# Kernel tuning notes

Hardware: AMD Instinct MI355X
Metric: run time of the kernel (lower is better)

The kernel has to match this reference:

```python
import jax, jax.numpy as jnp
from jax import lax
import numpy as np

D_MODEL = 1024
BATCH = 2
SEQ = 8192
DEPTH = 2
DEC_BATCH = 8
DEC_SEQ = 4096

GRID_W = 64
NA_HEAD_DIM = 32
NA_HEADS = D_MODEL // NA_HEAD_DIM
NA_ROWS = 8
NA_COLS = 16
NA_Q_COLS = 16
NA_K_COLS = NA_Q_COLS + NA_COLS
RWKV_HEAD_DIM = 64
RWKV_HEADS = D_MODEL // RWKV_HEAD_DIM
DECAY_LORA = 64
ICLR_LORA = 64
GATE_LORA = 160
GN_EPS = 64e-5
D_FF = 2816
N_EXPERTS = 8
TOP_K = 2
D_EXPERT = 3584
LN_EPS = 1e-5
N_EVEN = (DEPTH + 1) // 2
N_ODD = DEPTH // 2
ALPHA = (2 * DEPTH) ** 0.25
BETA = (8 * DEPTH) ** -0.25


def layer_norm(x, g, b):
    xf = x.astype(jnp.float32)
    xc = xf - jnp.mean(xf, axis=-1, keepdims=True)
    var = jnp.mean(xc * xc, axis=-1, keepdims=True)
    return (xc * lax.rsqrt(var + LN_EPS) * g.astype(jnp.float32) + b.astype(jnp.float32)).astype(x.dtype)


def _na_column_layout():
    n_cb = GRID_W // NA_Q_COLS
    q_cols = np.arange(GRID_W).reshape(n_cb, NA_Q_COLS)
    q_start = np.clip(q_cols - NA_COLS // 2, 0, GRID_W - NA_COLS)
    blk_start = np.clip(np.arange(n_cb) * NA_Q_COLS - NA_COLS // 2, 0, GRID_W - NA_K_COLS)
    key_cols = blk_start[:, None] + np.arange(NA_K_COLS)
    kc = key_cols[:, None, :]
    valid = (kc >= q_start[..., None]) & (kc < q_start[..., None] + NA_COLS)
    dc_idx = np.clip(kc - q_cols[..., None] + NA_COLS - 1, 0, 2 * NA_COLS - 2)
    return key_cols, valid, dc_idx


def neighbourhood_attention(x, w_qkv, rpb, w_o):
    b, l, d = x.shape
    rows = l // GRID_W
    kr = min(NA_ROWS, rows)
    n_cb = GRID_W // NA_Q_COLS
    key_cols, valid, dc_idx = _na_column_layout()
    qkv = jnp.einsum('bld,de->ble', x, w_qkv).reshape(b, rows, GRID_W, 3, NA_HEADS, NA_HEAD_DIM)
    q = qkv[:, :, :, 0] * (NA_HEAD_DIM ** -0.5)
    k = qkv[:, :, :, 1]
    v = qkv[:, :, :, 2]
    mask = np.broadcast_to(valid[:, :, None, :], (n_cb, NA_Q_COLS, kr, NA_K_COLS)).reshape(n_cb, NA_Q_COLS, kr * NA_K_COLS)

    def row_block(r):
        rs = jnp.clip(r - kr // 2, 0, rows - kr)
        q_r = lax.dynamic_index_in_dim(q, r, axis=1, keepdims=False).reshape(b, n_cb, NA_Q_COLS, NA_HEADS, NA_HEAD_DIM)

        def gather(t):
            t_r = lax.dynamic_slice_in_dim(t, rs, kr, axis=1)[:, :, key_cols]
            return jnp.moveaxis(t_r, 2, 1).reshape(b, n_cb, kr * NA_K_COLS, NA_HEADS, NA_HEAD_DIM)

        k_blk = gather(k)
        v_blk = gather(v)
        dr_idx = rs + jnp.arange(kr) - r + NA_ROWS - 1
        bias = rpb[:, dr_idx][:, :, dc_idx]
        bias = jnp.transpose(bias, (0, 2, 3, 1, 4)).reshape(NA_HEADS, n_cb, NA_Q_COLS, kr * NA_K_COLS)
        s = jnp.einsum('bcqhd,bckhd->bhcqk', q_r, k_blk).astype(jnp.float32) + bias.astype(jnp.float32)
        s = jnp.where(mask, s, -jnp.inf)
        p = jax.nn.softmax(s, axis=-1).astype(v.dtype)
        o = jnp.einsum('bhcqk,bckhd->bcqhd', p, v_blk)
        return o.reshape(b, GRID_W, d)

    out = lax.map(row_block, jnp.arange(rows))
    out = jnp.moveaxis(out, 0, 1).reshape(b, l, d)
    return jnp.einsum('bld,de->ble', out, w_o)


def _delta_rule_scan(r, w, k, v, a, bb, reverse):
    def step(S, inp):
        r_t, w_t, k_t, v_t, a_t, b_t = inp
        sa = jnp.einsum('bhvk,bhk->bhv', S, a_t)
        S = S * w_t[:, :, None, :] + sa[..., None] * b_t[:, :, None, :] + v_t[..., None] * k_t[:, :, None, :]
        return S, jnp.einsum('bhvk,bhk->bhv', S, r_t)
    s0 = jnp.zeros(r.shape[1:3] + (RWKV_HEAD_DIM, RWKV_HEAD_DIM), jnp.float32)
    _, y = lax.scan(step, s0, (r, w, k, v, a, bb), reverse=reverse)
    return jnp.moveaxis(y, 0, 1)


def rwkv7_bidirectional(x, mu, w_rkv, w0, w1, w2, a0, a1, a2, g1, g2, k_k, k_a, r_k, lnx_g, lnx_b, w_o):
    b, l, d = x.shape
    f32 = jnp.float32
    xp = jnp.pad(x, ((0, 0), (1, 1), (0, 0)))
    xx = 0.5 * (xp[:, :-2] + xp[:, 2:]) - x
    mix = lambda i: x + xx * mu[i]
    r, k, v = jnp.einsum('nbld,nde->nble', jnp.stack([mix(0), mix(2), mix(3)]), w_rkv)
    wl = w0[:, None, None, :] + jnp.einsum('zblr,zrd->zbld', jnp.tanh(jnp.einsum('bld,zdr->zblr', mix(1), w1)), w2)
    decay = jnp.exp(-jnp.exp(-jax.nn.softplus(-wl.astype(f32)) - 0.5))
    a = jax.nn.sigmoid((a0[:, None, None, :] + jnp.einsum('zblr,zrd->zbld', jnp.einsum('bld,zdr->zblr', mix(4), a1), a2)).astype(f32))
    g = jnp.einsum('blr,rd->bld', jax.nn.sigmoid(jnp.einsum('bld,dr->blr', mix(5), g1)), g2)
    heads = lambda t: t.reshape(t.shape[:-1] + (RWKV_HEADS, RWKV_HEAD_DIM))
    rf, kf, vf = heads(r.astype(f32)), heads(k.astype(f32)), heads(v.astype(f32))
    kk = heads(k.astype(f32) * k_k.astype(f32))
    kk = kk / jnp.maximum(jnp.sqrt(jnp.sum(kk * kk, axis=-1, keepdims=True)), 1e-12)
    a_h = heads(a)
    k_dir = kf[None] * (1.0 + (a_h - 1.0) * heads(k_a.astype(f32)))
    bb = kk[None] * a_h
    decay = heads(decay)
    tm = lambda t: jnp.moveaxis(t, 1, 0)
    r_t, v_t, na_t = tm(rf), tm(vf), tm(-kk)
    y_f = _delta_rule_scan(r_t, tm(decay[0]), tm(k_dir[0]), v_t, na_t, tm(bb[0]), reverse=False)
    y_b = _delta_rule_scan(r_t, tm(decay[1]), tm(k_dir[1]), v_t, na_t, tm(bb[1]), reverse=True)
    y = y_f + y_b
    yc = y - jnp.mean(y, axis=-1, keepdims=True)
    yn = (yc * lax.rsqrt(jnp.mean(yc * yc, axis=-1, keepdims=True) + GN_EPS)).reshape(b, l, d)
    yn = yn * lnx_g.astype(f32) + lnx_b.astype(f32)
    bonus = (jnp.sum(rf * (k_dir[0] + k_dir[1]) * r_k.astype(f32), axis=-1, keepdims=True) * vf).reshape(b, l, d)
    out = ((yn + bonus) * g.astype(f32)).astype(x.dtype)
    return jnp.einsum('bld,de->ble', out, w_o)


def swiglu(x, w_gate, w_up, w_down):
    h = jax.nn.silu(jnp.einsum('bld,df->blf', x, w_gate)) * jnp.einsum('bld,df->blf', x, w_up)
    return jnp.einsum('blf,fd->bld', h, w_down)


def moe_swiglu(x, w_router, b_router, w_gate, w_up, w_down):
    logits = jnp.einsum('bld,de->ble', x, w_router).astype(jnp.float32) + b_router.astype(jnp.float32)
    top_v, top_i = lax.top_k(logits, TOP_K)
    gates = jax.nn.softmax(top_v, axis=-1)
    combine = jnp.sum(jax.nn.one_hot(top_i, N_EXPERTS, dtype=jnp.float32) * gates[..., None], axis=-2).astype(x.dtype)
    out = jnp.zeros_like(x)
    for e in range(N_EXPERTS):
        out = out + combine[..., e:e + 1] * swiglu(x, w_gate[e], w_up[e], w_down[e])
    return out


def encoder_trunk(x, na_w_qkv, na_rpb, na_w_o, ffn_w_gate, ffn_w_up, ffn_w_down,
                  rwkv_mu, rwkv_w_rkv, rwkv_w0, rwkv_w1, rwkv_w2, rwkv_a0, rwkv_a1, rwkv_a2,
                  rwkv_g1, rwkv_g2, rwkv_k_k, rwkv_k_a, rwkv_r_k, rwkv_lnx_g, rwkv_lnx_b, rwkv_w_o,
                  moe_w_router, moe_b_router, moe_w_gate, moe_w_up, moe_w_down,
                  ln_mix_g, ln_mix_b, ln_ffn_g, ln_ffn_b):
    for i in range(DEPTH):
        j = i // 2
        if i % 2 == 0:
            h = neighbourhood_attention(x, na_w_qkv[j], na_rpb[j], na_w_o[j])
        else:
            h = rwkv7_bidirectional(x, rwkv_mu[j], rwkv_w_rkv[j], rwkv_w0[j], rwkv_w1[j], rwkv_w2[j],
                                    rwkv_a0[j], rwkv_a1[j], rwkv_a2[j], rwkv_g1[j], rwkv_g2[j],
                                    rwkv_k_k[j], rwkv_k_a[j], rwkv_r_k[j], rwkv_lnx_g[j], rwkv_lnx_b[j], rwkv_w_o[j])
        x = layer_norm(ALPHA * x + h, ln_mix_g[i], ln_mix_b[i])
        if i % 2 == 0:
            f = swiglu(x, ffn_w_gate[j], ffn_w_up[j], ffn_w_down[j])
        else:
            f = moe_swiglu(x, moe_w_router[j], moe_b_router[j], moe_w_gate[j], moe_w_up[j], moe_w_down[j])
        x = layer_norm(ALPHA * x + f, ln_ffn_g[i], ln_ffn_b[i])
    return x


def setup_inputs(seed: int = 0) -> dict:
    key = jax.random.key(seed)
    ks = iter(jax.random.split(key, 64))
    nrm = lambda shape, scale: jax.random.normal(next(ks), shape, jnp.float32) * scale
    D = D_MODEL
    s = D ** -0.5
    inp = {}
    inp['x_prompt'] = nrm((BATCH, SEQ, D), 1.0)
    inp['x_sample'] = nrm((DEC_BATCH, DEC_SEQ, D), 1.0)
    inp['na_w_qkv'] = jnp.concatenate([nrm((N_EVEN, D, D), s), nrm((N_EVEN, D, D), s), nrm((N_EVEN, D, D), s * BETA)], axis=-1)
    inp['na_rpb'] = nrm((N_EVEN, NA_HEADS, 2 * NA_ROWS - 1, 2 * NA_COLS - 1), 0.02)
    inp['na_w_o'] = nrm((N_EVEN, D, D), s * BETA)
    inp['ffn_w_gate'] = nrm((N_EVEN, D, D_FF), s * BETA)
    inp['ffn_w_up'] = nrm((N_EVEN, D, D_FF), s * BETA)
    inp['ffn_w_down'] = nrm((N_EVEN, D_FF, D), D_FF ** -0.5 * BETA)
    inp['rwkv_mu'] = jax.random.uniform(next(ks), (N_ODD, 6, D), jnp.float32)
    inp['rwkv_w_rkv'] = jnp.stack([nrm((N_ODD, D, D), s), nrm((N_ODD, D, D), s), nrm((N_ODD, D, D), s * BETA)], axis=1)
    inp['rwkv_w0'] = jnp.linspace(-6.0, -1.0, D, dtype=jnp.float32) + 0.5 + nrm((N_ODD, 2, D), 0.1)
    inp['rwkv_w1'] = nrm((N_ODD, 2, D, DECAY_LORA), s)
    inp['rwkv_w2'] = nrm((N_ODD, 2, DECAY_LORA, D), 0.1 * DECAY_LORA ** -0.5)
    inp['rwkv_a0'] = nrm((N_ODD, 2, D), 0.1)
    inp['rwkv_a1'] = nrm((N_ODD, 2, D, ICLR_LORA), s)
    inp['rwkv_a2'] = nrm((N_ODD, 2, ICLR_LORA, D), 0.1 * ICLR_LORA ** -0.5)
    inp['rwkv_g1'] = nrm((N_ODD, D, GATE_LORA), s)
    inp['rwkv_g2'] = nrm((N_ODD, GATE_LORA, D), GATE_LORA ** -0.5)
    inp['rwkv_k_k'] = 0.85 + nrm((N_ODD, D), 0.02)
    inp['rwkv_k_a'] = 1.0 + nrm((N_ODD, D), 0.02)
    inp['rwkv_r_k'] = nrm((N_ODD, RWKV_HEADS, RWKV_HEAD_DIM), 0.1)
    inp['rwkv_lnx_g'] = 1.0 + nrm((N_ODD, D), 0.02)
    inp['rwkv_lnx_b'] = nrm((N_ODD, D), 0.02)
    inp['rwkv_w_o'] = nrm((N_ODD, D, D), s * BETA)
    inp['moe_w_router'] = nrm((N_ODD, D, N_EXPERTS), s)
    inp['moe_b_router'] = nrm((N_ODD, N_EXPERTS), 0.01)
    inp['moe_w_gate'] = nrm((N_ODD, N_EXPERTS, D, D_EXPERT), s * BETA)
    inp['moe_w_up'] = nrm((N_ODD, N_EXPERTS, D, D_EXPERT), s * BETA)
    inp['moe_w_down'] = nrm((N_ODD, N_EXPERTS, D_EXPERT, D), D_EXPERT ** -0.5 * BETA)
    inp['ln_mix_g'] = 1.0 + nrm((DEPTH, D), 0.02)
    inp['ln_mix_b'] = nrm((DEPTH, D), 0.02)
    inp['ln_ffn_g'] = 1.0 + nrm((DEPTH, D), 0.02)
    inp['ln_ffn_b'] = nrm((DEPTH, D), 0.02)
    return inp
# ... rest of the reference not shown
```

## Files before the change

### kernel.hip

```cpp
#include <hip/hip_runtime.h>
#include <hip/hip_cooperative_groups.h>
#include <cstdio>
namespace cg = cooperative_groups;

#define LAS __attribute__((address_space(3)))
typedef unsigned short bf16_t;
typedef short bf16x8 __attribute__((ext_vector_type(8)));
typedef float f32x4 __attribute__((ext_vector_type(4)));
typedef float f32x16 __attribute__((ext_vector_type(16)));
typedef unsigned u32x4 __attribute__((ext_vector_type(4)));
typedef unsigned u32x2 __attribute__((ext_vector_type(2)));

constexpr int T = 49152, D = 1024;
constexpr float ALPHA = 1.41421356237309515f;
constexpr size_t SZ = (size_t)T * 1024 * 2;
constexpr size_t OFF_WRT = 0;
constexpr size_t OFF_W2T = OFF_WRT + 14680064;
constexpr size_t OFF_G2T = OFF_W2T + 524288;
constexpr size_t OFF_RWOT = OFF_G2T + 524288;
constexpr size_t OFF_CNT = OFF_RWOT + 2097152;
constexpr size_t OFF_TOKE = OFF_CNT + 256;
constexpr size_t OFF_TOKG = OFF_TOKE + 393216;
constexpr size_t OFF_TOKP = OFF_TOKG + 393216;
constexpr size_t OFF_ROWL = OFF_TOKP + 393216;
// ... 418 lines not shown
}

__device__ __forceinline__ void ln_row2(const float* y0, const float* y1, const float* g, const float* b, int lane, f32x4 (&o0)[4], f32x4 (&o1)[4]) {
  f32x4 v[4], u[4]; float s0 = 0.f, s1 = 0.f;
#pragma unroll
  for (int k = 0; k < 4; ++k) { v[k] = *(const f32x4*)(y0 + k * 256 + lane * 4); u[k] = *(const f32x4*)(y1 + k * 256 + lane * 4); }
#pragma unroll
  for (int k = 0; k < 4; ++k) { s0 += v[k][0] + v[k][1] + v[k][2] + v[k][3]; s1 += u[k][0] + u[k][1] + u[k][2] + u[k][3]; }
  const float m0 = wave_sum(s0) * (1.f / 1024.f), m1 = wave_sum(s1) * (1.f / 1024.f); float q0 = 0.f, q1 = 0.f;
#pragma unroll
  for (int k = 0; k < 4; ++k) { v[k] = v[k] - m0; u[k] = u[k] - m1; q0 += v[k][0] * v[k][0] + v[k][1] * v[k][1] + v[k][2] * v[k][2] + v[k][3] * v[k][3]; q1 += u[k][0] * u[k][0] + u[k][1] * u[k][1] + u[k][2] * u[k][2] + u[k][3] * u[k][3]; }
  const float r0 = rsqrtf(wave_sum(q0) * (1.f / 1024.f) + 1e-5f), r1 = rsqrtf(wave_sum(q1) * (1.f / 1024.f) + 1e-5f);
#pragma unroll
  for (int k = 0; k < 4; ++k) { const f32x4 gg = *(const f32x4*)(g + k * 256 + lane * 4), bb = *(const f32x4*)(b + k * 256 + lane * 4); o0[k] = v[k] * r0 * gg + bb; o1[k] = u[k] * r1 * gg + bb; }
}

__device__ __forceinline__ void attn_phase(const bf16_t* __restrict__ QK, const bf16_t* __restrict__ VT, const float* __restrict__ EB, bf16_t* __restrict__ O) {
  const int tid = tid_(), lane = tid & 63, qi = lane & 15, g = lane >> 4;
  const int nw = gridDim.x * 8, w0 = blockIdx.x * 8 + (tid >> 6);
  const int krho = ((qi >> 2) * 8) + (qi & 3);
  int cur_combo = -1; f32x4 bias[8][2];
  for (int u = w0; u < 768 * 4 * 32; u += nw) {
    const int combo = u & 127, h = u & 31, c = (u >> 5) & 3, R = u >> 7;
    const float* eb = EB + (size_t)combo * (15 * 512) + lane * 8;
    if (combo != cur_combo) { cur_combo = combo;
#pragma unroll
      for (int i = 0; i < 8; ++i) { bias[i][0] = *(const f32x4*)(eb + (3 + i) * 512); bias[i][1] = *(const f32x4*)(eb + (3 + i) * 512 + 4); } }
    int seq_row0, rows; if (R < 256) { seq_row0 = R & ~127; rows = 128; } else { seq_row0 = 256 + ((R - 256) & ~63); rows = 64; }
    const int r = R - seq_row0; int rs = r - 4; rs = rs < 0 ? 0 : rs; rs = rs > rows - 8 ? rows - 8 : rs;
    const int blk = (c == 0) ? 0 : (c == 1) ? 8 : (c == 2) ? 24 : 32;
    const int qcol = 16 * c + qi;
    const bf16x8 qf = *(const bf16x8*)(QK + ((size_t)(R * 32 + h) * 64 + qcol) * 32 + g * 8);
    f32x4 s[8][2];
    const bf16_t* kbase = QK + (size_t)T * 1024 + ((size_t)((seq_row0 + rs) * 32 + h) * 64 + blk + krho) * 32 + g * 8;
#pragma unroll
    for (int i = 0; i < 8; ++i)
#pragma unroll
      for (int hh = 0; hh < 2; ++hh) {
        const bf16x8 kf = *(const bf16x8*)(kbase + (size_t)i * 65536 + hh * 128);
        s[i][hh] = __builtin_amdgcn_mfma_f32_16x16x32_bf16(kf, qf, (f32x4){0.f, 0.f, 0.f, 0.f}, 0, 0, 0);
      }
    if (rs - r == -4) {
#pragma unroll
      for (int i = 0; i < 8; ++i) { s[i][0] = s[i][0] + bias[i][0]; s[i][1] = s[i][1] + bias[i][1]; }
    } else {
      const float* ebr = eb + (rs - r + 7) * 512;
#pragma unroll
      for (int i = 0; i < 8; ++i) { s[i][0] = s[i][0] + *(const f32x4*)(ebr + i * 512); s[i][1] = s[i][1] + *(const f32x4*)(ebr + i * 512 + 4); }
    }
    float mx = -3.0e38f;
#pragma unroll
    for (int i = 0; i < 8; ++i)
#pragma unroll
      for (int hh = 0; hh < 2; ++hh) mx = fmaxf(fmaxf(mx, fmaxf(s[i][hh][0], s[i][hh][1])), fmaxf(s[i][hh][2], s[i][hh][3]));
    mx = fmaxf(mx, __shfl_xor(mx, 16)); mx = fmaxf(mx, __shfl_xor(mx, 32));
    float sum = 0.f;
#pragma unroll
    for (int i = 0; i < 8; ++i)
#pragma unroll
      for (int hh = 0; hh < 2; ++hh)
#pragma unroll
        for (int j = 0; j < 4; ++j) { const float e = __expf(s[i][hh][j] - mx); s[i][hh][j] = e; sum += e; }
    sum += __shfl_xor(sum, 16); sum += __shfl_xor(sum, 32);
    f32x4 o0 = {0.f, 0.f, 0.f, 0.f}, o1 = {0.f, 0.f, 0.f, 0.f};
#pragma unroll
    for (int i = 0; i < 8; ++i) {
      const u32x4 pu = pack8(s[i][0], s[i][1]); const bf16x8 pf = __builtin_bit_cast(bf16x8, pu);
      const bf16_t* vb = VT + (size_t)(seq_row0 + rs + i) * 65536 + (size_t)((h * 8 + (blk >> 3) + g) * 32 + qi) * 8;
      const bf16x8 v0 = *(const bf16x8*)vb, v1 = *(const bf16x8*)(vb + 16 * 8);
      o0 = __builtin_amdgcn_mfma_f32_16x16x32_bf16(v0, pf, o0, 0, 0, 0);
      o1 = __builtin_amdgcn_mfma_f32_16x16x32_bf16(v1, pf, o1, 0, 0, 0);
    }
    const float inv = 1.f / sum;
    bf16_t* op = O + (size_t)(R * 64 + qcol) * 1024 + h * 32 + g * 4;
    u32x2 a, b; a[0] = cvt_pk_bf16(o0[0] * inv, o0[1] * inv); a[1] = cvt_pk_bf16(o0[2] * inv, o0[3] * inv); b[0] = cvt_pk_bf16(o1[0] * inv, o1[1] * inv); b[1] = cvt_pk_bf16(o1[2] * inv, o1[3] * inv);
    *(u32x2*)op = a; *(u32x2*)(op + 16) = b;
  }
}

constexpr int SC_WD = 0, SC_AA = 2048, SC_KD = 4096, SC_BB = 6144, SC_NA = 8192, SC_RR = 10240, SC_VV = 12288, SC_YO = 14336;
typedef float f32x2 __attribute__((ext_vector_type(2)));
#define LO2(v) __builtin_shufflevector(v, v, 0, 1)
#define HI2(v) __builtin_shufflevector(v, v, 2, 3)
template <int NR> __device__ __forceinline__ void scan_steps(LAS float* L, int z, int vrow, int ko, f32x2 (&St)[2][4]) {
  const int sstep = z ? -64 : 64; const LAS float* bp = L + ko * 8 + (z ? 31 * 64 : 0);
  const LAS float* vp = L + SC_VV + vrow + (z ? 31 * 64 : 0); LAS float* yp = L + SC_YO + vrow + (z ? 31 * 64 : 0);
  f32x4 c[10]; float cv[NR];
  c[0] = *(const LAS f32x4*)(bp + SC_NA); c[1] = *(const LAS f32x4*)(bp + SC_NA + 4); c[2] = *(const LAS f32x4*)(bp + SC_WD); c[3] = *(const LAS f32x4*)(bp + SC_WD + 4);
  c[4] = *(const LAS f32x4*)(bp + SC_BB); c[5] = *(const LAS f32x4*)(bp + SC_BB + 4); c[6] = *(const LAS f32x4*)(bp + SC_KD); c[7] = *(const LAS f32x4*)(bp + SC_KD + 4);
  c[8] = *(const LAS f32x4*)(bp + SC_RR); c[9] = *(const LAS f32x4*)(bp + SC_RR + 4);
#pragma unroll
  for (int r = 0; r < NR; ++r) cv[r] = vp[r];
#pragma unroll 4
  for (int si = 0; si < 32; ++si) {
    f32x4 n[10]; float nv[NR];
    const LAS float* bn = bp + ((si < 31) ? sstep : 0); const LAS float* vn = vp + ((si < 31) ? sstep : 0);
    n[0] = *(const LAS f32x4*)(bn + SC_NA); n[1] = *(const LAS f32x4*)(bn + SC_NA + 4); n[2] = *(const LAS f32x4*)(bn + SC_WD); n[3] = *(const LAS f32x4*)(bn + SC_WD + 4);
    n[4] = *(const LAS f32x4*)(bn + SC_BB); n[5] = *(const LAS f32x4*)(bn + SC_BB + 4); n[6] = *(const LAS f32x4*)(bn + SC_KD); n[7] = *(const LAS f32x4*)(bn + SC_KD + 4);
    n[8] = *(const LAS f32x4*)(bn + SC_RR); n[9] = *(const LAS f32x4*)(bn + SC_RR + 4);
#pragma unroll
    for (int r = 0; r < NR; ++r) nv[r] = vn[r];
    float sa[NR], yy[NR];
#pragma unroll
    for (int r = 0; r < NR; ++r) { f32x2 p1 = St[r][0] * LO2(c[0]), p2 = St[r][1] * HI2(c[0]); p1 = St[r][2] * LO2(c[1]) + p1; p2 = St[r][3] * HI2(c[1]) + p2; p1 = p1 + p2; sa[r] = p1[0] + p1[1]; }
#pragma unroll
    for (int r = 0; r < NR; ++r) sa[r] = red8(sa[r]);
#pragma unroll
    for (int r = 0; r < NR; ++r) { const f32x2 s2 = {sa[r], sa[r]}, v2 = {cv[r], cv[r]};
      St[r][0] = St[r][0] * LO2(c[2]) + (s2 * LO2(c[4]) + v2 * LO2(c[6])); St[r][1] = St[r][1] * HI2(c[2]) + (s2 * HI2(c[4]) + v2 * HI2(c[6]));
      St[r][2] = St[r][2] * LO2(c[3]) + (s2 * LO2(c[5]) + v2 * LO2(c[7])); St[r][3] = St[r][3] * HI2(c[3]) + (s2 * HI2(c[5]) + v2 * HI2(c[7])); }
#pragma unroll
    for (int r = 0; r < NR; ++r) { f32x2 q1 = St[r][0] * LO2(c[8]), q2 = St[r][1] * HI2(c[8]); q1 = St[r][2] * LO2(c[9]) + q1; q2 = St[r][3] * HI2(c[9]) + q2; q1 = q1 + q2; yy[r] = q1[0] + q1[1]; }
#pragma unroll
    for (int r = 0; r < NR; ++r) yy[r] = red8(yy[r]);
    if (ko == 0) {
#pragma unroll
      for (int r = 0; r < NR; ++r) yp[r] = yy[r]; }
#pragma unroll
    for (int j = 0; j < 10; ++j) c[j] = n[j];
#pragma unroll
    for (int r = 0; r < NR; ++r) cv[r] = nv[r];
    bp = bn; vp = vn; yp += sstep;
  }
}
__device__ __forceinline__ int chain_chunks(int chain) { return chain < 0 ? 0 : (chain < 64 ? 256 : 128); }
__device__ __forceinline__ void scan_block(unsigned char* ws, LAS float* Lall, int chainA, int modeA, int rbA, int chainB, int modeB, int rbB) {
  const int tid = tid_(), wid = tid >> 6, lane = tid & 63, grp = wid >> 2, gw4 = wid & 3, gtid = tid & 255;
  const int chain = grp ? chainB : chainA, mode = grp ? modeB : modeA, rowbase = grp ? rbB : rbA;
  LAS float* L = Lall + grp * 16384;
  const int nA = chain_chunks(chainA), nB = chain_chunks(chainB), nloop = nA > nB ? nA : nB;
  const int cc = chain < 0 ? 0 : chain;
  int h, z, Lq; size_t tok0;
  if (cc < 64) { h = (cc & 31) >> 1; z = cc & 1; Lq = 8192; tok0 = (size_t)(cc >> 5) * 8192; }
  else { const int c2 = cc - 64; h = (c2 & 31) >> 1; z = c2 & 1; Lq = 4096; tok0 = 16384 + (size_t)(c2 >> 5) * 4096; }
  const int nchunk = chain < 0 ? 0 : Lq / 32;
  const bf16_t* RKV = (const bf16_t*)(ws + OFF_RKV); const bf16_t* LBWA = (const bf16_t*)(ws + OFF_LBWA); const bf16_t* W2T = (const bf16_t*)(ws + OFF_W2T);
  bf16_t* Y = (bf16_t*)(ws + (z ? OFF_YB : OFF_YF)); float* bonus = (float*)(ws + OFF_BONUS);
  const int tk = gtid >> 3, c8 = (gtid & 7) * 8, ch0 = h * 64 + c8;
  const int ko = lane & 7, vl = lane >> 3, vrow = mode ? rowbase + gw4 * 8 + vl : gw4 * 16 + vl * 2;
  const int mat = gw4 >> 1, ntile = gw4 & 1;
  const f32x4 kk0 = *(const f32x4*)(INP(18) + ch0), kk1 = *(const f32x4*)(INP(18) + ch0 + 4), ka0 = *(const f32x4*)(INP(19) + ch0), ka1 = *(const f32x4*)(INP(19) + ch0 + 4);
  const f32x4 rk0 = *(const f32x4*)(INP(20) + ch0), rk1 = *(const f32x4*)(INP(20) + ch0 + 4);
  bf16x8 bfrag[4]; const int chb = h * 64 + ntile * 32 + (lane & 31);
#pragma unroll
  for (int ks = 0; ks < 4; ++ks) bfrag[ks] = *(const bf16x8*)(W2T + ((size_t)(mat * 2 + z) * 1024 + chb) * 64 + ks * 16 + (lane >> 5) * 8);
  const float bias0 = (mat ? INP(13) : INP(10))[z * 1024 + chb];
  u32x4 rawr, rawk, rawv; bf16x8 afrag[4];
  { const size_t tb = tok0 + (size_t)(z ? (nchunk > 0 ? nchunk - 1 : 0) : 0) * 32; const bf16_t* rp = RKV + (tb + tk) * 3072 + ch0;
    rawr = *(const u32x4*)rp; rawk = *(const u32x4*)(rp + 1024); rawv = *(const u32x4*)(rp + 2048);
#pragma unroll
    for (int ks = 0; ks < 4; ++ks) afrag[ks] = *(const bf16x8*)(LBWA + (tb + (lane & 31)) * 256 + mat * 128 + z * 64 + ks * 16 + (lane >> 5) * 8); }
  f32x2 St[2][4];
#pragma unroll
  for (int r = 0; r < 2; ++r)
#pragma unroll
    for (int j = 0; j < 4; ++j) St[r][j] = (f32x2){0.f, 0.f};
  for (int ci = 0; ci < nloop; ++ci) {
    const bool act = ci < nchunk;
    const size_t tb = tok0 + (size_t)(act ? (z ? nchunk - 1 - ci : ci) : 0) * 32;
    if (act) {
      f32x16 acc;
#pragma unroll
      for (int j = 0; j < 16; ++j) acc[j] = 0.f;
#pragma unroll
      for (int ks = 0; ks < 4; ++ks) acc = __builtin_amdgcn_mfma_f32_32x32x16_bf16(afrag[ks], bfrag[ks], acc, 0, 0, 0);
      LAS float* dst = L + (mat ? SC_AA : SC_WD) + ntile * 32 + (lane & 31);
#pragma unroll
      for (int rg = 0; rg < 16; ++rg) { const int row = (rg & 3) + 8 * (rg >> 2) + 4 * (lane >> 5); const float sg = sigmoidf_(acc[rg] + bias0);
        dst[row * 64] = mat ? sg : __expf(-0.60653065971263342f * sg); }
    }
    __syncthreads();
    if (act) {
      float r8[8], k8[8], kx[8]; float ss = 0.f;
#pragma unroll
      for (int j = 0; j < 4; ++j) { r8[2 * j] = bflo(rawr[j]); r8[2 * j + 1] = bfhi(rawr[j]); k8[2 * j] = bflo(rawk[j]); k8[2 * j + 1] = bfhi(rawk[j]); }
#pragma unroll
      for (int j = 0; j < 8; ++j) { kx[j] = k8[j] * (j < 4 ? kk0[j & 3] : kk1[j & 3]); ss += kx[j] * kx[j]; }
      ss = red8(ss); const float inv = __builtin_amdgcn_rsqf(fmaxf(ss, 1e-24f));
      const f32x4 a0 = *(const LAS f32x4*)(L + SC_AA + tk * 64 + c8), a1 = *(const LAS f32x4*)(L + SC_AA + tk * 64 + c8 + 4);
      f32x4 kd[2], bb[2], na[2], rr[2], vv[2]; float bon = 0.f;
#pragma unroll
      for (int j = 0; j < 8; ++j) { const float a = (j < 4 ? a0[j & 3] : a1[j & 3]), kav = (j < 4 ? ka0[j & 3] : ka1[j & 3]), rkv = (j < 4 ? rk0[j & 3] : rk1[j & 3]);
        const float kn = kx[j] * inv, kdv = k8[j] * (1.f + (a - 1.f) * kav); kd[j >> 2][j & 3] = kdv; bb[j >> 2][j & 3] = kn * a; na[j >> 2][j & 3] = -kn; rr[j >> 2][j & 3] = r8[j]; bon += r8[j] * kdv * rkv; }
#pragma unroll
      for (int j = 0; j < 4; ++j) { vv[j >> 1][(j & 1) * 2] = bflo(rawv[j]); vv[j >> 1][(j & 1) * 2 + 1] = bfhi(rawv[j]); }
      LAS float* lp = L + tk * 64 + c8;
      *(LAS f32x4*)(lp + SC_KD) = kd[0]; *(LAS f32x4*)(lp + SC_KD + 4) = kd[1]; *(LAS f32x4*)(lp + SC_BB) = bb[0]; *(LAS f32x4*)(lp + SC_BB + 4) = bb[1];
      *(LAS f32x4*)(lp + SC_NA) = na[0]; *(LAS f32x4*)(lp + SC_NA + 4) = na[1]; *(LAS f32x4*)(lp + SC_RR) = rr[0]; *(LAS f32x4*)(lp + SC_RR + 4) = rr[1];
      *(LAS f32x4*)(lp + SC_VV) = vv[0]; *(LAS f32x4*)(lp + SC_VV + 4) = vv[1];
      bon = red8(bon); if ((gtid & 7) == 0 && rowbase == 0) bonus[((tb + tk) * 16 + h) * 2 + z] = bon;
    }
    __syncthreads();
    if (act && ci + 1 < nchunk) { const size_t tn = tok0 + (size_t)(z ? nchunk - 2 - ci : ci + 1) * 32; const bf16_t* rp = RKV + (tn + tk) * 3072 + ch0;
      rawr = *(const u32x4*)rp; rawk = *(const u32x4*)(rp + 1024); rawv = *(const u32x4*)(rp + 2048);
#pragma unroll
      for (int ks = 0; ks < 4; ++ks) afrag[ks] = *(const bf16x8*)(LBWA + (tn + (lane & 31)) * 256 + mat * 128 + z * 64 + ks * 16 + (lane >> 5) * 8); }
    if (act) { if (mode) scan_steps<1>(L, z, vrow, ko, St); else scan_steps<2>(L, z, vrow, ko, St); }
    __syncthreads();
    if (act) {
      if (mode) { const int c4 = rowbase + (gtid & 7) * 4; const f32x4 yv = *(const LAS f32x4*)(L + SC_YO + tk * 64 + c4); u32x2 o; o[0] = cvt_pk_bf16(yv[0], yv[1]); o[1] = cvt_pk_bf16(yv[2], yv[3]);
        *(u32x2*)(Y + (tb + tk) * 1024 + h * 64 + c4) = o; }
      else { const f32x4 y0 = *(const LAS f32x4*)(L + SC_YO + tk * 64 + c8), y1 = *(const LAS f32x4*)(L + SC_YO + tk * 64 + c8 + 4);
        *(u32x4*)(Y + (tb + tk) * 1024 + ch0) = pack8(y0, y1); }
    }
  }
  __syncthreads();
}

__global__ void __launch_bounds__(512, 2) mega(Params p) {
  cg::grid_group grid = cg::this_grid();
  LAS unsigned char* lds = (LAS unsigned char*)shm;
  LAS int* TS = (LAS int*)(lds + LDS_TS);
  unsigned char* ws = p.ws;
  { const unsigned* ka = (const unsigned*)__builtin_amdgcn_kernarg_segment_ptr(); if (threadIdx.x < 66) ((LAS unsigned*)(lds + LDS_TAB))[threadIdx.x] = ka[threadIdx.x]; }
  __syncthreads();
  const int G = gridDim.x, nw = G * 8;
  const long ngt = (long)G * 512;
#define PH_VARS const int tid = tid_(), lane = tid & 63, wid = tid >> 6, gw = blockIdx.x * 8 + wid; const long gt = (long)blockIdx.x * 512 + tid; (void)lane; (void)gw; (void)gt;
  float* X = p.X;

  { PH_VARS
  {
    int rot = 0; float* tile = (float*)shm;
    const float* wqkv = INP(2);
    rot = cvt_run(mkjob(wqkv, 3072, 1024, 1024, (bf16_t*)(ws + OFF_WQKT), 1024, 0, 0, nullptr, 0.17677669529663687f, 0), tile, rot);
    rot = cvt_run(mkjob(wqkv + 1024, 3072, 1024, 1024, (bf16_t*)(ws + OFF_WQKT), 1024, 1024, 0, nullptr, 1.f, 0), tile, rot);
    rot = cvt_run(mkjob(wqkv + 2048, 3072, 1024, 1024, (bf16_t*)(ws + OFF_WVT), 1024, 0, 0, nullptr, 1.f, 0), tile, rot);
    rot = cvt_run(mkjob(INP(4), 1024, 1024, 1024, (bf16_t*)(ws + OFF_WOT), 1024, 0, 0, nullptr, 1.f, 0), tile, rot);
    rot = cvt_run(mkjob(INP(5), 2816, 1024, 2816, (bf16_t*)(ws + OFF_WGUT), 1024, 0, 0, nullptr, 1.f, 1), tile, rot);
    rot = cvt_run(mkjob(INP(6), 2816, 1024, 2816, (bf16_t*)(ws + OFF_WGUT), 1024, 128, 0, nullptr, 1.f, 1), tile, rot);
    rot = cvt_run(mkjob(INP(7), 1024, 2816, 1024, (bf16_t*)(ws + OFF_WDT), 2816, 0, 0, nullptr, 1.f, 0), tile, rot);
    bf16_t* wrt = (bf16_t*)(ws + OFF_WRT); const float* mu = INP(8);
    for (int half = 0; half < 2; ++half) {
      const int c0 = half * 1024;
      rot = cvt_run(mkjob(INP(9), 1024, 1024, 1024, wrt, 2048, 0, c0, half ? mu + 0 * 1024 : nullptr, 1.f, 0), tile, rot);
      rot = cvt_run(mkjob(INP(9) + 1048576, 1024, 1024, 1024, wrt, 2048, 1024, c0, half ? mu + 2 * 1024 : nullptr, 1.f, 0), tile, rot);
      rot = cvt_run(mkjob(INP(9) + 2097152, 1024, 1024, 1024, wrt, 2048, 2048, c0, half ? mu + 3 * 1024 : nullptr, 1.f, 0), tile, rot);
      rot = cvt_run(mkjob(INP(11), 64, 1024, 64, wrt, 2048, 3072, c0, half ? mu + 1 * 1024 : nullptr, 1.f, 0), tile, rot);
      rot = cvt_run(mkjob(INP(11) + 65536, 64, 1024, 64, wrt, 2048, 3136, c0, half ? mu + 1 * 1024 : nullptr, 1.f, 0), tile, rot);
      rot = cvt_run(mkjob(INP(14), 64, 1024, 64, wrt, 2048, 3200, c0, half ? mu + 4 * 1024 : nullptr, 1.f, 0), tile, rot);
      rot = cvt_run(mkjob(INP(14) + 65536, 64, 1024, 64, wrt, 2048, 3264, c0, half ? mu + 4 * 1024 : nullptr, 1.f, 0), tile, rot);
      rot = cvt_run(mkjob(INP(16), 160, 1024, 160, wrt, 2048, 3328, c0, half ? mu + 5 * 1024 : nullptr, 1.f, 0), tile, rot);
    }
    rot = cvt_run(mkjob(nullptr, 0, 2048, 96, wrt, 2048, 3488, 0, nullptr, 1.f, 0), tile, rot);
    bf16_t* w2t = (bf16_t*)(ws + OFF_W2T);
    rot = cvt_run(mkjob(INP(12), 1024, 64, 1024, w2t, 64, 0, 0, nullptr, 1.f, 0), tile, rot);
    rot = cvt_run(mkjob(INP(12) + 65536, 1024, 64, 1024, w2t, 64, 1024, 0, nullptr, 1.f, 0), tile, rot);
    rot = cvt_run(mkjob(INP(15), 1024, 64, 1024, w2t, 64, 2048, 0, nullptr, 1.f, 0), tile, rot);
    rot = cvt_run(mkjob(INP(15) + 65536, 1024, 64, 1024, w2t, 64, 3072, 0, nullptr, 1.f, 0), tile, rot);
    rot = cvt_run(mkjob(INP(17), 1024, 160, 1024, (bf16_t*)(ws + OFF_G2T), 256, 0, 0, nullptr, 1.f, 0), tile, rot);
    rot = cvt_run(mkjob(nullptr, 0, 96, 1024, (bf16_t*)(ws + OFF_G2T), 256, 0, 160, nullptr, 1.f, 0), tile, rot);
    rot = cvt_run(mkjob(INP(23), 1024, 1024, 1024, (bf16_t*)(ws + OFF_RWOT), 1024, 0, 0, nullptr, 1.f, 0), tile, rot);
    bf16_t* xb = (bf16_t*)(ws + OFF_XB);
    { const float* x0 = INP(0); const float* x1 = INP(1);
    for (long i0 = gt; i0 < (long)T * 256; i0 += 4 * ngt) { f32x4 v[4];
#pragma unroll
      for (int u = 0; u < 4; ++u) { const long i = i0 + u * ngt; if (i < (long)T * 256) v[u] = (i < 16384L * 256) ? *(const f32x4*)(x0 + i * 4) : *(const f32x4*)(x1 + (i - 16384L * 256) * 4); }
#pragma unroll
      for (int u = 0; u < 4; ++u) { const long i = i0 + u * ngt; if (i < (long)T * 256) { *(f32x4*)(X + i * 4) = v[u]; u32x2 o; o[0] = cvt_pk_bf16(v[u][0], v[u][1]); o[1] = cvt_pk_bf16(v[u][2], v[u][3]); *(u32x2*)(xb + i * 4) = o; } } } }
    { float* EBt = (float*)(ws + OFF_EB); const float* rpb = INP(3);
      for (long i = gt; i < 128L * 15 * 512; i += ngt) { const int e = (int)(i & 7), ln = (int)((i >> 3) & 63), dr = (int)((i >> 9) % 15), combo = (int)((i >> 9) / 15);
        const int h = combo & 31, c = combo >> 5, qi = ln & 15, g = ln >> 4; const int blk = (c == 0) ? 0 : (c == 1) ? 8 : (c == 2) ? 24 : 32;
        const int kcol = blk + g * 8 + e, qcol = 16 * c + qi; int qstart = qcol - 8; qstart = qstart < 0 ? 0 : qstart; qstart = qstart > 48 ? 48 : qstart;
        const bool valid = (kcol >= qstart) && (kcol < qstart + 16); int dc = kcol - qcol + 15; dc = dc < 0 ? 0 : dc; dc = dc > 30 ? 30 : dc;
        EBt[i] = valid ? rpb[(h * 15 + dr) * 31 + dc] : -3.0e38f; } }
    int* cnt = (int*)(ws + OFF_CNT); int* rowl = (int*)(ws + OFF_ROWL);
    if (gt < 16) cnt[gt] = 0;
    if (blockIdx.x == 0) for (int i = tid; i < XCD_BAR_WORDS; i += 512) ((unsigned*)(ws + OFF_BAR))[i] = 0u;
    if (tid < 2) ((LAS unsigned*)(lds + LDS_TS + 80))[tid] = 0u;
    for (long i = gt; i < 102400; i += ngt) rowl[i] = -1;
  }
  }
  grid.sync();
  __syncthreads();
  const XcdBarrier xb = xcd_barrier_post((unsigned*)(ws + OFF_BAR), (volatile LAS unsigned*)(lds + LDS_TS + 80));
  { PH_VARS
  { Gemm g{(const bf16_t*)(ws + OFF_XB), (const bf16_t*)(ws + OFF_WQKT), 1024}; StaticOrder S; S.init(T, 2048); EpiQK2 E{(bf16_t*)(ws + OFF_QK)}; gemm_phase(lds, g, S, E); }
  { Gemm g{(const bf16_t*)(ws + OFF_WVT), (const bf16_t*)(ws + OFF_XB), 1024}; StaticOrder S; S.init(1024, T); EpiVT E{(bf16_t*)(ws + OFF_VT)}; gemm_phase(lds, g, S, E); }
  }
  xcd_barrier(xb);
  { PH_VARS
  attn_phase((const bf16_t*)(ws + OFF_QK), (const bf16_t*)(ws + OFF_VT), (const float*)(ws + OFF_EB), (bf16_t*)(ws + OFF_O));
  }
  xcd_barrier(xb);
  { PH_VARS
  { Gemm g{(const bf16_t*)(ws + OFF_O), (const bf16_t*)(ws + OFF_WOT), 1024}; StaticOrder S; S.init(T, 1024); EpiResid E{X}; gemm_phase(lds, g, S, E); }
  }
  xcd_barrier(xb);
  { PH_VARS
  { bf16_t* xb = (bf16_t*)(ws + OFF_XB);
    for (int row = gw; row < T; row += 2 * nw) { const int rw1 = (row + nw < T) ? row + nw : row; f32x4 oo[2][4]; ln_row2(X + (size_t)row * 1024, X + (size_t)rw1 * 1024, INP(29), INP(30), lane, oo[0], oo[1]);
#pragma unroll
      for (int h = 0; h < 2; ++h) { const int rr = h ? rw1 : row;
#pragma unroll
        for (int k = 0; k < 4; ++k) { *(f32x4*)(X + (size_t)rr * 1024 + k * 256 + lane * 4) = oo[h][k]; u32x2 q; q[0] = cvt_pk_bf16(oo[h][k][0], oo[h][k][1]); q[1] = cvt_pk_bf16(oo[h][k][2], oo[h][k][3]); *(u32x2*)(xb + (size_t)rr * 1024 + k * 256 + lane * 4) = q; } } } }
  }
  xcd_barrier(xb);
  { PH_VARS
  { Gemm g{(const bf16_t*)(ws + OFF_XB), (const bf16_t*)(ws + OFF_WGUT), 1024}; StaticOrder S; S.init(T, 5632); EpiSwiglu E{(bf16_t*)(ws + OFF_H), 2816, 1 << 20, 0}; gemm_phase(lds, g, S, E); }
  }
  xcd_barrier(xb);
  { Gemm g{(const bf16_t*)(ws + OFF_H), (const bf16_t*)(ws + OFF_WDT), 2816}; StaticOrder S; S.init(T, 1024); EpiResid E{X}; gemm_phase(lds, g, S, E); }
  xcd_barrier(xb);
  { PH_VARS
  for (int row = gw; row < T; row += 2 * nw) { const int rw1 = (row + nw < T) ? row + nw : row; f32x4 oo[2][4]; ln_row2(X + (size_t)row * 1024, X + (size_t)rw1 * 1024, INP(31), INP(32), lane, oo[0], oo[1]);
#pragma unroll
    for (int h = 0; h < 2; ++h)
#pragma unroll
      for (int k = 0; k < 4; ++k) *(f32x4*)(X + (size_t)(h ? rw1 : row) * 1024 + k * 256 + lane * 4) = oo[h][k]; }
  }
  xcd_barrier(xb);
  { PH_VARS
  { bf16_t* xb2 = (bf16_t*)(ws + OFF_XB2);
    for (int row = gw; row < T; row += nw) {
      const int s0 = row < 16384 ? (row & ~8191) : 16384 + ((row - 16384) & ~4095), len = row < 16384 ? 8192 : 4096;
      const bool hm = row > s0, hp = row < s0 + len - 1;
#pragma unroll
      for (int k = 0; k < 4; ++k) { const size_t off = (size_t)row * 1024 + k * 256 + lane * 4; const f32x4 x = *(const f32x4*)(X + off);
        const f32x4 xm = hm ? *(const f32x4*)(X + off - 1024) : (f32x4){0.f, 0.f, 0.f, 0.f}, xp = hp ? *(const f32x4*)(X + off + 1024) : (f32x4){0.f, 0.f, 0.f, 0.f};
        const f32x4 xx = (xm + xp) * 0.5f - x; u32x2 a, b; a[0] = cvt_pk_bf16(x[0], x[1]); a[1] = cvt_pk_bf16(x[2], x[3]); b[0] = cvt_pk_bf16(xx[0], xx[1]); b[1] = cvt_pk_bf16(xx[2], xx[3]);
        bf16_t* dp = xb2 + (size_t)row * 2048 + k * 256 + lane * 4; *(u32x2*)dp = a; *(u32x2*)(dp + 1024) = b; } } }
  }
  xcd_barrier(xb);
  { PH_VARS
  { Gemm g{(const bf16_t*)(ws + OFF_XB2), (const bf16_t*)(ws + OFF_WRT), 2048}; StaticOrder S; S.init(T, 3584); EpiRwkv E{(bf16_t*)(ws + OFF_RKV), (bf16_t*)(ws + OFF_LBWA), (bf16_t*)(ws + OFF_LBG)}; gemm_phase(lds, g, S, E); }
  }
  xcd_barrier(xb);
  { PH_VARS
  { LAS float* L = (LAS float*)lds; const int b = blockIdx.x;
    for (int round = 0; round < 320; ++round) {
      int cA, mA = 0, rA = 0, cB = -1;
      if (G == 256) { if (round > 0) break; if (b < 128) { cA = b >> 1; mA = 1; rA = (b & 1) * 32; } else { cA = 64 + (b - 128) * 2; cB = cA + 1; } }
      else { cA = b + round * G; if (cA >= 320) break; }
      scan_block(ws, L, cA, mA, rA, cB, 0, 0);
    }
  }
  }
  xcd_barrier(xb);
  { PH_VARS
  { bf16_t* yf = (bf16_t*)(ws + OFF_YF); const bf16_t* yb = (const bf16_t*)(ws + OFF_YB); const bf16_t* rkv = (const bf16_t*)(ws + OFF_RKV); const float* bonus = (const float*)(ws + OFF_BONUS);
    for (int row = gw; row < T; row += nw) {
      const size_t off = (size_t)row * 1024 + lane * 16; const u32x4 a0 = *(const u32x4*)(yf + off), a1 = *(const u32x4*)(yf + off + 8), b0 = *(const u32x4*)(yb + off), b1 = *(const u32x4*)(yb + off + 8);
      const u32x4 v0 = *(const u32x4*)(rkv + (size_t)row * 3072 + 2048 + lane * 16), v1 = *(const u32x4*)(rkv + (size_t)row * 3072 + 2048 + lane * 16 + 8);
      float y[16], vv[16]; float s = 0.f;
#pragma unroll
      for (int j = 0; j < 4; ++j) { y[2 * j] = bflo(a0[j]) + bflo(b0[j]); y[2 * j + 1] = bfhi(a0[j]) + bfhi(b0[j]); y[8 + 2 * j] = bflo(a1[j]) + bflo(b1[j]); y[8 + 2 * j + 1] = bfhi(a1[j]) + bfhi(b1[j]);
        vv[2 * j] = bflo(v0[j]); vv[2 * j + 1] = bfhi(v0[j]); vv[8 + 2 * j] = bflo(v1[j]); vv[8 + 2 * j + 1] = bfhi(v1[j]); }
#pragma unroll
      for (int j = 0; j < 16; ++j) s += y[j];
      const float mean = red4(s) * (1.f / 64.f); float q = 0.f;
#pragma unroll
      for (int j = 0; j < 16; ++j) { y[j] -= mean; q += y[j] * y[j]; }
      const float rstd = rsqrtf(red4(q) * (1.f / 64.f) + 64e-5f);
      const float* bp = bonus + ((size_t)row * 16 + (lane >> 2)) * 2; const float bsum = bp[0] + bp[1];
      u32x4 o0, o1;
#pragma unroll
      for (int j = 0; j < 4; ++j) { const f32x4 gg = *(const f32x4*)(INP(21) + lane * 16 + j * 4), bb = *(const f32x4*)(INP(22) + lane * 16 + j * 4); float t[4];
#pragma unroll
        for (int e = 0; e < 4; ++e) t[e] = y[j * 4 + e] * rstd * gg[e] + bb[e] + bsum * vv[j * 4 + e];
        const unsigned lo = cvt_pk_bf16(t[0], t[1]), hi = cvt_pk_bf16(t[2], t[3]);
        if (j < 2) { o0[2 * j] = lo; o0[2 * j + 1] = hi; } else { o1[2 * (j - 2)] = lo; o1[2 * (j - 2) + 1] = hi; } }
      *(u32x4*)(yf + off) = o0; *(u32x4*)(yf + off + 8) = o1; } }
  }
  xcd_barrier(xb);
  { PH_VARS
  { Gemm g{(const bf16_t*)(ws + OFF_LBG), (const bf16_t*)(ws + OFF_G2T), 256}; StaticOrder S; S.init(T, 1024); EpiMulPre E{(bf16_t*)(ws + OFF_YF)}; gemm_phase(lds, g, S, E); }
  }
  xcd_barrier(xb);
  { PH_VARS
  { Gemm g{(const bf16_t*)(ws + OFF_YF), (const bf16_t*)(ws + OFF_RWOT), 1024}; StaticOrder S; S.init(T, 1024); EpiResid E{X}; gemm_phase(lds, g, S, E); }
  }
  xcd_barrier(xb);
  { PH_VARS
  { bf16_t* xb = (bf16_t*)(ws + OFF_XBM); int* cnt = (int*)(ws + OFF_CNT); int* tokE = (int*)(ws + OFF_TOKE); float* tokG = (float*)(ws + OFF_TOKG); int* tokP = (int*)(ws + OFF_TOKP);
    const float* wr = INP(24); const float* br = INP(25);
    LAS int* lc = (LAS int*)(lds + 100000);
    if (tid < 16) lc[tid] = 0;
    __syncthreads();
    for (int row = gw; row < T; row += nw) { f32x4 o[4]; ln_row(X + (size_t)row * 1024, INP(29) + 1024, INP(30) + 1024, lane, o);
      float lg[8];
#pragma unroll
      for (int e = 0; e < 8; ++e) lg[e] = 0.f;
#pragma unroll
      for (int k = 0; k < 4; ++k) {
#pragma unroll
        for (int j = 0; j < 4; ++j) { const float* wp = wr + (size_t)(k * 256 + lane * 4 + j) * 8; const f32x4 wa = *(const f32x4*)wp, wb = *(const f32x4*)(wp + 4); const float xv = o[k][j];
          lg[0] += xv * wa[0]; lg[1] += xv * wa[1]; lg[2] += xv * wa[2]; lg[3] += xv * wa[3]; lg[4] += xv * wb[0]; lg[5] += xv * wb[1]; lg[6] += xv * wb[2]; lg[7] += xv * wb[3]; }
        *(f32x4*)(X + (size_t)row * 1024 + k * 256 + lane * 4) = o[k] * ALPHA; u32x2 q; q[0] = cvt_pk_bf16(o[k][0], o[k][1]); q[1] = cvt_pk_bf16(o[k][2], o[k][3]); *(u32x2*)(xb + (size_t)row * 1024 + k * 256 + lane * 4) = q; }
#pragma unroll
      for (int e = 0; e < 8; ++e) lg[e] = wave_sum(lg[e]) + br[e];
      int e0 = 0; float v0 = lg[0];
#pragma unroll
      for (int e = 1; e < 8; ++e) if (lg[e] > v0) { v0 = lg[e]; e0 = e; }
      int e1 = -1; float v1 = -3.0e38f;
#pragma unroll
      for (int e = 0; e < 8; ++e) if (e != e0 && lg[e] > v1) { v1 = lg[e]; e1 = e; }
      if (lane == 0) { const float ex = __expf(v1 - v0), g0 = 1.f / (1.f + ex), g1 = ex * g0;
        const int p0 = __hip_atomic_fetch_add(lc + e0, 1, __ATOMIC_RELAXED, __HIP_MEMORY_SCOPE_WORKGROUP), p1 = __hip_atomic_fetch_add(lc + 8 + e1, 1, __ATOMIC_RELAXED, __HIP_MEMORY_SCOPE_WORKGROUP);
        tokE[row * 2] = e0; tokE[row * 2 + 1] = e1; tokG[row * 2] = g0; tokG[row * 2 + 1] = g1; tokP[row * 2] = p0; tokP[row * 2 + 1] = p1; } }
    __syncthreads();
    if (tid < 16) lc[16 + tid] = atomicAdd(cnt + tid, lc[tid]);
    __syncthreads();
    if (lane < 2) for (int row = gw; row < T; row += nw) tokP[row * 2 + lane] += lc[16 + lane * 8 + tokE[row * 2 + lane]];
    __syncthreads();
    int rot = 0; float* tile = (float*)shm;
    for (int e = 0; e < 8; ++e) {
      rot = cvt_run(mkjob(INP(26) + (size_t)e * 1024 * 3584, 3584, 1024, 3584, (bf16_t*)(ws + OFF_WMGU) + (size_t)e * 7168 * 1024, 1024, 0, 0, nullptr, 1.f, 1), tile, rot);
      rot = cvt_run(mkjob(INP(27) + (size_t)e * 1024 * 3584, 3584, 1024, 3584, (bf16_t*)(ws + OFF_WMGU) + (size_t)e * 7168 * 1024, 1024, 128, 0, nullptr, 1.f, 1), tile, rot);
      rot = cvt_run(mkjob(INP(28) + (size_t)e * 3584 * 1024, 1024, 3584, 1024, (bf16_t*)(ws + OFF_WMD) + (size_t)e * 1024 * 3584, 3584, 0, 0, nullptr, 1.f, 0), tile, rot);
    }
  }
  }
  xcd_barrier(xb);
  { PH_VARS
  { const int* cnt = (const int*)(ws + OFF_CNT);
    __syncthreads();
    if (tid == 0) { int a = 0; for (int k = 0; k < 16; ++k) { TS[k] = a; a += (cnt[k] + 255) >> 8; } TS[16] = a; }
// ... 58 lines not shown
```

Before: 7.597 ms.

## Use idle scan warp group as LoRA helper with double-buffered decay tiles

In the long-sequence scan blocks, the previously idle second warp group now computes the decay/ICLR LoRA tiles for the next chunk into a double-buffered LDS region. The scanning group then skips that MFMA work and reads the precomputed tile at an alternating offset. The scan direction also becomes a template parameter, the unroll goes from 4 to 8, the dot-product reductions become sequential FMA chains, and the ko==0 store guard is removed. This is meant to take LoRA work off the serial scan's critical path, at the cost of more LDS traffic, redundant stores and added register pressure.

Result: faster. 7.425 ms (-2.3%).

```diff
diff --git a/kernel.hip b/kernel.hip
--- a/kernel.hip
+++ b/kernel.hip
@@ -524,27 +524,27 @@
 typedef float f32x2 __attribute__((ext_vector_type(2)));
 #define LO2(v) __builtin_shufflevector(v, v, 0, 1)
 #define HI2(v) __builtin_shufflevector(v, v, 2, 3)
-template <int NR> __device__ __forceinline__ void scan_steps(LAS float* L, int z, int vrow, int ko, f32x2 (&St)[2][4]) {
-  const int sstep = z ? -64 : 64; const LAS float* bp = L + ko * 8 + (z ? 31 * 64 : 0);
+template <int NR, int z> __device__ __forceinline__ void scan_steps(LAS float* L, int wdo, int vrow, int ko, f32x2 (&St)[2][4]) {
+  constexpr int sstep = z ? -64 : 64; const LAS float* bp = L + ko * 8 + (z ? 31 * 64 : 0);
   const LAS float* vp = L + SC_VV + vrow + (z ? 31 * 64 : 0); LAS float* yp = L + SC_YO + vrow + (z ? 31 * 64 : 0);
   f32x4 c[10]; float cv[NR];
-  c[0] = *(const LAS f32x4*)(bp + SC_NA); c[1] = *(const LAS f32x4*)(bp + SC_NA + 4); c[2] = *(const LAS f32x4*)(bp + SC_WD); c[3] = *(const LAS f32x4*)(bp + SC_WD + 4);
+  c[0] = *(const LAS f32x4*)(bp + SC_NA); c[1] = *(const LAS f32x4*)(bp + SC_NA + 4); c[2] = *(const LAS f32x4*)(bp + SC_WD + wdo); c[3] = *(const LAS f32x4*)(bp + SC_WD + wdo + 4);
   c[4] = *(const LAS f32x4*)(bp + SC_BB); c[5] = *(const LAS f32x4*)(bp + SC_BB + 4); c[6] = *(const LAS f32x4*)(bp + SC_KD); c[7] = *(const LAS f32x4*)(bp + SC_KD + 4);
   c[8] = *(const LAS f32x4*)(bp + SC_RR); c[9] = *(const LAS f32x4*)(bp + SC_RR + 4);
 #pragma unroll
   for (int r = 0; r < NR; ++r) cv[r] = vp[r];
-#pragma unroll 4
+#pragma unroll 8
   for (int si = 0; si < 32; ++si) {
     f32x4 n[10]; float nv[NR];
     const LAS float* bn = bp + ((si < 31) ? sstep : 0); const LAS float* vn = vp + ((si < 31) ? sstep : 0);
-    n[0] = *(const LAS f32x4*)(bn + SC_NA); n[1] = *(const LAS f32x4*)(bn + SC_NA + 4); n[2] = *(const LAS f32x4*)(bn + SC_WD); n[3] = *(const LAS f32x4*)(bn + SC_WD + 4);
+    n[0] = *(const LAS f32x4*)(bn + SC_NA); n[1] = *(const LAS f32x4*)(bn + SC_NA + 4); n[2] = *(const LAS f32x4*)(bn + SC_WD + wdo); n[3] = *(const LAS f32x4*)(bn + SC_WD + wdo + 4);
     n[4] = *(const LAS f32x4*)(bn + SC_BB); n[5] = *(const LAS f32x4*)(bn + SC_BB + 4); n[6] = *(const LAS f32x4*)(bn + SC_KD); n[7] = *(const LAS f32x4*)(bn + SC_KD + 4);
     n[8] = *(const LAS f32x4*)(bn + SC_RR); n[9] = *(const LAS f32x4*)(bn + SC_RR + 4);
 #pragma unroll
     for (int r = 0; r < NR; ++r) nv[r] = vn[r];
     float sa[NR], yy[NR];
 #pragma unroll
-    for (int r = 0; r < NR; ++r) { f32x2 p1 = St[r][0] * LO2(c[0]), p2 = St[r][1] * HI2(c[0]); p1 = St[r][2] * LO2(c[1]) + p1; p2 = St[r][3] * HI2(c[1]) + p2; p1 = p1 + p2; sa[r] = p1[0] + p1[1]; }
+    for (int r = 0; r < NR; ++r) { f32x2 p1 = St[r][0] * LO2(c[0]); p1 = St[r][1] * HI2(c[0]) + p1; p1 = St[r][2] * LO2(c[1]) + p1; p1 = St[r][3] * HI2(c[1]) + p1; sa[r] = p1[0] + p1[1]; }
 #pragma unroll
     for (int r = 0; r < NR; ++r) sa[r] = red8(sa[r]);
 #pragma unroll
@@ -552,12 +552,11 @@
       St[r][0] = St[r][0] * LO2(c[2]) + (s2 * LO2(c[4]) + v2 * LO2(c[6])); St[r][1] = St[r][1] * HI2(c[2]) + (s2 * HI2(c[4]) + v2 * HI2(c[6]));
       St[r][2] = St[r][2] * LO2(c[3]) + (s2 * LO2(c[5]) + v2 * LO2(c[7])); St[r][3] = St[r][3] * HI2(c[3]) + (s2 * HI2(c[5]) + v2 * HI2(c[7])); }
 #pragma unroll
-    for (int r = 0; r < NR; ++r) { f32x2 q1 = St[r][0] * LO2(c[8]), q2 = St[r][1] * HI2(c[8]); q1 = St[r][2] * LO2(c[9]) + q1; q2 = St[r][3] * HI2(c[9]) + q2; q1 = q1 + q2; yy[r] = q1[0] + q1[1]; }
+    for (int r = 0; r < NR; ++r) { f32x2 q1 = St[r][0] * LO2(c[8]); q1 = St[r][1] * HI2(c[8]) + q1; q1 = St[r][2] * LO2(c[9]) + q1; q1 = St[r][3] * HI2(c[9]) + q1; yy[r] = q1[0] + q1[1]; }
 #pragma unroll
     for (int r = 0; r < NR; ++r) yy[r] = red8(yy[r]);
-    if (ko == 0) {
-#pragma unroll
-      for (int r = 0; r < NR; ++r) yp[r] = yy[r]; }
+#pragma unroll
+    for (int r = 0; r < NR; ++r) yp[r] = yy[r];
 #pragma unroll
     for (int j = 0; j < 10; ++j) c[j] = n[j];
 #pragma unroll
@@ -570,6 +569,7 @@
   const int tid = tid_(), wid = tid >> 6, lane = tid & 63, grp = wid >> 2, gw4 = wid & 3, gtid = tid & 255;
   const int chain = grp ? chainB : chainA, mode = grp ? modeB : modeA, rowbase = grp ? rbB : rbA;
   LAS float* L = Lall + grp * 16384;
+  const bool helper = (mode == 2), helped = (grp == 0) && (modeB == 2);
   const int nA = chain_chunks(chainA), nB = chain_chunks(chainB), nloop = nA > nB ? nA : nB;
   const int cc = chain < 0 ? 0 : chain;
   int h, z, Lq; size_t tok0;
@@ -597,29 +597,26 @@
   for (int r = 0; r < 2; ++r)
 #pragma unroll
     for (int j = 0; j < 4; ++j) St[r][j] = (f32x2){0.f, 0.f};
+#define LORA_TILE(BASE) do { f32x16 acc; \
+      _Pragma("unroll") for (int j = 0; j < 16; ++j) acc[j] = 0.f; \
+      _Pragma("unroll") for (int ks = 0; ks < 4; ++ks) acc = __builtin_amdgcn_mfma_f32_32x32x16_bf16(afrag[ks], bfrag[ks], acc, 0, 0, 0); \
+      LAS float* dst = (BASE) + (mat ? SC_AA : SC_WD) + ntile * 32 + (lane & 31); \
+      _Pragma("unroll") for (int rg = 0; rg < 16; ++rg) { const int row = (rg & 3) + 8 * (rg >> 2) + 4 * (lane >> 5); const float sg = sigmoidf_(acc[rg] + bias0); \
+        dst[row * 64] = mat ? sg : __expf(-0.60653065971263342f * sg); } } while (0)
+  if (helper && nchunk > 0) { LORA_TILE(Lall); }
   for (int ci = 0; ci < nloop; ++ci) {
-    const bool act = ci < nchunk;
+    const bool act = ci < nchunk; const int wdo = helped ? ((ci & 1) ? 16384 : 0) : 0;
     const size_t tb = tok0 + (size_t)(act ? (z ? nchunk - 1 - ci : ci) : 0) * 32;
-    if (act) {
-      f32x16 acc;
-#pragma unroll
-      for (int j = 0; j < 16; ++j) acc[j] = 0.f;
-#pragma unroll
-      for (int ks = 0; ks < 4; ++ks) acc = __builtin_amdgcn_mfma_f32_32x32x16_bf16(afrag[ks], bfrag[ks], acc, 0, 0, 0);
-      LAS float* dst = L + (mat ? SC_AA : SC_WD) + ntile * 32 + (lane & 31);
-#pragma unroll
-      for (int rg = 0; rg < 16; ++rg) { const int row = (rg & 3) + 8 * (rg >> 2) + 4 * (lane >> 5); const float sg = sigmoidf_(acc[rg] + bias0);
-        dst[row * 64] = mat ? sg : __expf(-0.60653065971263342f * sg); }
-    }
-    __syncthreads();
-    if (act) {
+    if (act && !helped && !helper) { LORA_TILE(L); }
+    __syncthreads();
+    if (act && !helper) {
       float r8[8], k8[8], kx[8]; float ss = 0.f;
 #pragma unroll
       for (int j = 0; j < 4; ++j) { r8[2 * j] = bflo(rawr[j]); r8[2 * j + 1] = bfhi(rawr[j]); k8[2 * j] = bflo(rawk[j]); k8[2 * j + 1] = bfhi(rawk[j]); }
 #pragma unroll
       for (int j = 0; j < 8; ++j) { kx[j] = k8[j] * (j < 4 ? kk0[j & 3] : kk1[j & 3]); ss += kx[j] * kx[j]; }
       ss = red8(ss); const float inv = __builtin_amdgcn_rsqf(fmaxf(ss, 1e-24f));
-      const f32x4 a0 = *(const LAS f32x4*)(L + SC_AA + tk * 64 + c8), a1 = *(const LAS f32x4*)(L + SC_AA + tk * 64 + c8 + 4);
+      const f32x4 a0 = *(const LAS f32x4*)(L + wdo + SC_AA + tk * 64 + c8), a1 = *(const LAS f32x4*)(L + wdo + SC_AA + tk * 64 + c8 + 4);
       f32x4 kd[2], bb[2], na[2], rr[2], vv[2]; float bon = 0.f;
 #pragma unroll
       for (int j = 0; j < 8; ++j) { const float a = (j < 4 ? a0[j & 3] : a1[j & 3]), kav = (j < 4 ? ka0[j & 3] : ka1[j & 3]), rkv = (j < 4 ? rk0[j & 3] : rk1[j & 3]);
@@ -634,12 +631,13 @@
     }
     __syncthreads();
     if (act && ci + 1 < nchunk) { const size_t tn = tok0 + (size_t)(z ? nchunk - 2 - ci : ci + 1) * 32; const bf16_t* rp = RKV + (tn + tk) * 3072 + ch0;
-      rawr = *(const u32x4*)rp; rawk = *(const u32x4*)(rp + 1024); rawv = *(const u32x4*)(rp + 2048);
-#pragma unroll
-      for (int ks = 0; ks < 4; ++ks) afrag[ks] = *(const bf16x8*)(LBWA + (tn + (lane & 31)) * 256 + mat * 128 + z * 64 + ks * 16 + (lane >> 5) * 8); }
-    if (act) { if (mode) scan_steps<1>(L, z, vrow, ko, St); else scan_steps<2>(L, z, vrow, ko, St); }
-    __syncthreads();
-    if (act) {
+      if (!helper) { rawr = *(const u32x4*)rp; rawk = *(const u32x4*)(rp + 1024); rawv = *(const u32x4*)(rp + 2048); }
+#pragma unroll
+      for (int ks = 0; ks < 4; ++ks) afrag[ks] = *(const bf16x8*)(LBWA + (tn + (lane & 31)) * 256 + mat * 128 + z * 64 + ks * 16 + (lane >> 5) * 8);
+      if (helper) { LORA_TILE(Lall + (((ci + 1) & 1) ? 16384 : 0)); } }
+    if (act && !helper) { if (mode) { if (z) scan_steps<1, 1>(L, wdo, vrow, ko, St); else scan_steps<1, 0>(L, wdo, vrow, ko, St); } else { if (z) scan_steps<2, 1>(L, wdo, vrow, ko, St); else scan_steps<2, 0>(L, wdo, vrow, ko, St); } }
+    __syncthreads();
+    if (act && !helper) {
       if (mode) { const int c4 = rowbase + (gtid & 7) * 4; const f32x4 yv = *(const LAS f32x4*)(L + SC_YO + tk * 64 + c4); u32x2 o; o[0] = cvt_pk_bf16(yv[0], yv[1]); o[1] = cvt_pk_bf16(yv[2], yv[3]);
         *(u32x2*)(Y + (tb + tk) * 1024 + h * 64 + c4) = o; }
       else { const f32x4 y0 = *(const LAS f32x4*)(L + SC_YO + tk * 64 + c8), y1 = *(const LAS f32x4*)(L + SC_YO + tk * 64 + c8 + 4);
@@ -647,6 +645,7 @@
     }
   }
   __syncthreads();
+#undef LORA_TILE
 }
 
 __global__ void __launch_bounds__(512, 2) mega(Params p) {
@@ -771,10 +770,10 @@
   { PH_VARS
   { LAS float* L = (LAS float*)lds; const int b = blockIdx.x;
     for (int round = 0; round < 320; ++round) {
-      int cA, mA = 0, rA = 0, cB = -1;
-      if (G == 256) { if (round > 0) break; if (b < 128) { cA = b >> 1; mA = 1; rA = (b & 1) * 32; } else { cA = 64 + (b - 128) * 2; cB = cA + 1; } }
+      int cA, mA = 0, rA = 0, cB = -1, mB = 0;
+      if (G == 256) { if (round > 0) break; if (b < 128) { cA = b >> 1; mA = 1; rA = (b & 1) * 32; cB = cA; mB = 2; } else { cA = 64 + (b - 128) * 2; cB = cA + 1; } }
       else { cA = b + round * G; if (cA >= 320) break; }
-      scan_block(ws, L, cA, mA, rA, cB, 0, 0);
+      scan_block(ws, L, cA, mA, rA, cB, mB, 0);
     }
   }
   }
```
